# Performance work log

Hardware: AMD Instinct MI355X
Metric: run time of the kernel (lower is better)

Reference implementation:

```python
import functools
import jax, jax.numpy as jnp
from jax import lax
import numpy as np

D_MODEL = 1024
BATCH = 4
SEQ = 4096
DEPTH = 2
DEC_BATCH = 32
DEC_SEQ = 8
PAST_LEN = 8192
PAGE_SIZE = 128

CONV_DIM = D_MODEL // 4
CONV_W = 3
HG_WIDTH = D_MODEL // 4
HG_HEADS = 4
HG_DK = HG_WIDTH // HG_HEADS
HG_DV = HG_WIDTH // HG_HEADS
HG_CHUNK = 64
ATT_WIDTH = D_MODEL // 2
HEAD_DIM = 64
N_HEADS = ATT_WIDTH // HEAD_DIM
N_KV = 4
KV_WIDTH = N_KV * HEAD_DIM
IDX_HEADS = 8
IDX_DIM = 32
TOPK_MAX = 256
Q_BLOCK = 128
MIX_WIDTH = CONV_DIM + HG_WIDTH + ATT_WIDTH
N_MEM = 256
X_HEADS = 4
X_HEAD_DIM = 128
X_WIDTH = X_HEADS * X_HEAD_DIM
D_FF = 4 * D_MODEL
ROPE_THETA = 10000.0
LN_EPS = 1e-5
DN_ALPHA = (2 * DEPTH) ** 0.25
DN_BETA = (8 * DEPTH) ** -0.25
SPLIT_SIZES = (CONV_DIM, CONV_DIM, CONV_DIM, HG_WIDTH, HG_WIDTH, HG_WIDTH, HG_WIDTH,
               ATT_WIDTH, KV_WIDTH, KV_WIDTH, IDX_HEADS * IDX_DIM, IDX_DIM, IDX_HEADS)
SPLIT_POINTS = tuple(int(s) for s in np.cumsum(SPLIT_SIZES)[:-1])
N_IN = sum(SPLIT_SIZES)


F32 = jnp.float32


def layer_norm(x, g, b):
    xf = x.astype(F32)
    mu = xf.mean(-1, keepdims=True)
    var = jnp.square(xf - mu).mean(-1, keepdims=True)
    return ((xf - mu) * lax.rsqrt(var + LN_EPS) * g.astype(F32) + b.astype(F32)).astype(x.dtype)


def rope(x, pos):
    half = x.shape[-1] // 2
    inv = ROPE_THETA ** (-jnp.arange(half, dtype=F32) / half)
    ang = pos.astype(F32)[:, None] * inv[None, :]
    cos, sin = jnp.cos(ang)[:, None, :], jnp.sin(ang)[:, None, :]
    x1, x2 = x[..., :half].astype(F32), x[..., half:].astype(F32)
    return jnp.concatenate([x1 * cos - x2 * sin, x2 * cos + x1 * sin], axis=-1).astype(x.dtype)


def short_gated_conv(h, bg, cg, w_conv, buf):
    u = cg * h
    ext = jnp.concatenate([buf.astype(u.dtype), u], axis=1)
    L = u.shape[1]
    y = sum(w_conv[j] * ext[:, j:j + L] for j in range(CONV_W))
    return bg * y, ext[:, ext.shape[1] - (CONV_W - 1):]


def hgrn_lower_bounds(logits):
    p = jax.nn.softmax(logits.astype(F32), axis=0)
    c = jnp.cumsum(p, axis=0)
    return c - c[0:1]


def hgrn2_chunked(q, k, v, logf, s0):
    B, L, H, DK = q.shape
    C = HG_CHUNK if L % HG_CHUNK == 0 else L
    n = L // C
    def chunks(a):
        return a.reshape(B, n, C, H, a.shape[-1]).transpose(1, 0, 3, 2, 4).astype(F32)
    causal = jnp.tril(jnp.ones((C, C), bool))[:, :, None]
    def step(S, inp):
        qi, ki, vi, gi = inp
        b = jnp.cumsum(gi, axis=2)
        inter = jnp.einsum('bhtk,bhkv->bhtv', qi * jnp.exp(b), S)
        diff = b[:, :, :, None, :] - b[:, :, None, :, :]
        decay = jnp.exp(jnp.where(causal, diff, -jnp.inf))
        att = jnp.einsum('bhtk,bhtsk,bhsk->bhts', qi, decay, ki)
        intra = jnp.einsum('bhts,bhsv->bhtv', att, vi)
        bC = b[:, :, -1:, :]
        S_new = jnp.exp(bC[:, :, 0, :])[..., None] * S + jnp.einsum('bhsk,bhsv->bhkv', ki * jnp.exp(bC - b), vi)
        return S_new, inter + intra
    S, o = lax.scan(step, s0.astype(F32), (chunks(q), chunks(k), chunks(v), chunks(logf)))
    o = o.transpose(1, 0, 3, 2, 4).reshape(B, L, H, v.shape[-1])
    return o, S


def index_scores(qi, ki, wi):
    dots = jnp.einsum('bthd,bsd->bths', qi.astype(F32), ki.astype(F32))
    return jnp.einsum('bth,bths->bts', wi.astype(F32), jax.nn.relu(dots))


def sparse_attend(q, kg, vg, ok):
    B, T = q.shape[:2]
    qg = q.reshape(B, T, N_KV, N_HEADS // N_KV, HEAD_DIM).astype(F32)
    s = jnp.einsum('btngd,btknd->btngk', qg, kg.astype(F32)) * (HEAD_DIM ** -0.5)
    s = jnp.where(ok[:, :, None, None, :], s, -jnp.inf)
    p = jax.nn.softmax(s, axis=-1)
    o = jnp.einsum('btngk,btknd->btngd', p, vg.astype(F32))
    return o.reshape(B, T, N_HEADS, HEAD_DIM).astype(q.dtype)


def take_rows(a, idx):
    return jax.vmap(lambda aa, ii: aa[ii])(a, idx)


def dsa_prompt(q, k, v, qi, ki, wi):
    B, T = q.shape[:2]
    ksel = min(TOPK_MAX, T // 4)
    key_pos = jnp.arange(T)
    def block(i):
        t0 = i * Q_BLOCK
        sl = lambda a: lax.dynamic_slice_in_dim(a, t0, Q_BLOCK, axis=1)
        qpos = t0 + jnp.arange(Q_BLOCK)
        score = index_scores(sl(qi), ki, sl(wi))
        score = jnp.where(key_pos[None, None, :] <= qpos[None, :, None], score, -jnp.inf)
        _, idx = lax.top_k(score, ksel)
        ok = idx <= qpos[None, :, None]
        return sparse_attend(sl(q), take_rows(k, idx), take_rows(v, idx), ok)
    out = lax.map(block, jnp.arange(T // Q_BLOCK))
    return jnp.moveaxis(out, 0, 1).reshape(B, T, N_HEADS, HEAD_DIM)


def dsa_sample(q, k, v, qi, ki, wi, cache_k, cache_v, cache_kidx, page_table, layer):
    DB, T = q.shape[:2]
    page = cache_k.shape[2]
    past = page_table.shape[1] * page
    L = past + T
    ksel = min(TOPK_MAX, L // 4)
    ki_past = cache_kidx[layer, page_table].reshape(DB, past, IDX_DIM)
    ki_all = jnp.concatenate([ki_past.astype(ki.dtype), ki], axis=1)
    qpos = past + jnp.arange(T)
    score = index_scores(qi, ki_all, wi)
    score = jnp.where(jnp.arange(L)[None, None, :] <= qpos[None, :, None], score, -jnp.inf)
    _, idx = lax.top_k(score, ksel)
    ok = idx <= qpos[None, :, None]
    is_new = (idx >= past)[..., None, None]
    pidx = jnp.minimum(idx, past - 1)
    phys = jax.vmap(lambda pt, j: pt[j])(page_table, pidx // page)
    off = pidx % page
    nidx = jnp.clip(idx - past, 0, T - 1)
    kg = jnp.where(is_new, take_rows(k, nidx), cache_k[layer, phys, off].astype(k.dtype))
    vg = jnp.where(is_new, take_rows(v, nidx), cache_v[layer, phys, off].astype(v.dtype))
    return sparse_attend(q, kg, vg, ok)


def token_mixer(x, pos, w_in_l, w_conv_l, lb_l, hg_norm_l, w_out_l, conv_buf, hg_s0, attend):
    B, L, _ = x.shape
    z = x @ w_in_l
    (c_h, c_b, c_c, g_q, g_f, g_i, g_g, a_q, a_k, a_v, a_qi, a_ki, a_w) = jnp.split(z, SPLIT_POINTS, axis=-1)
    y_conv, conv_state = short_gated_conv(c_h, c_b, c_c, w_conv_l, conv_buf)
    sig = jax.nn.sigmoid(g_f.astype(F32))
    f = lb_l + (1.0 - lb_l) * sig
    kk = (1.0 - lb_l) * (1.0 - sig)
    heads = lambda a: a.reshape(B, L, HG_HEADS, a.shape[-1] // HG_HEADS)
    o_hg, hg_state = hgrn2_chunked(heads(g_q), heads(kk), heads(g_i), heads(jnp.log(f)), hg_s0)
    o_hg = o_hg * lax.rsqrt(jnp.mean(jnp.square(o_hg), -1, keepdims=True) + LN_EPS)
    o_hg = o_hg * hg_norm_l.astype(F32).reshape(HG_HEADS, HG_DV)
    y_hg = (o_hg.reshape(B, L, HG_WIDTH) * jax.nn.sigmoid(g_g.astype(F32))).astype(x.dtype)
    q = rope(a_q.reshape(B, L, N_HEADS, HEAD_DIM), pos)
    k = rope(a_k.reshape(B, L, N_KV, HEAD_DIM), pos)
    v = a_v.reshape(B, L, N_KV, HEAD_DIM)
    qi = rope(a_qi.reshape(B, L, IDX_HEADS, IDX_DIM), pos) * (IDX_DIM ** -0.5)
    ki = rope(a_ki[:, :, None, :], pos)[:, :, 0, :]
    wi = a_w * (IDX_HEADS ** -0.5)
    y_att = attend(q, k, v, qi, ki, wi).reshape(B, L, ATT_WIDTH)
    y = jnp.concatenate([y_conv, y_hg, y_att.astype(x.dtype)], axis=-1) @ w_out_l
    return y, conv_state, hg_state, k, v, ki


def cross_and_ffn(h, mk, mv, w_xq_l, w_xo_l, g2, b2, w_up_l, w_down_l, g3, b3):
    B, T, _ = h.shape
    q = (h @ w_xq_l).reshape(B, T, X_HEADS, X_HEAD_DIM)
    s = jnp.einsum('bthd,bmhd->bhtm', q.astype(F32), mk.astype(F32)) * (X_HEAD_DIM ** -0.5)
    p = jax.nn.softmax(s, axis=-1)
    o = jnp.einsum('bhtm,bmhd->bthd', p, mv.astype(F32)).reshape(B, T, X_WIDTH).astype(h.dtype)
    h = layer_norm(DN_ALPHA * h + o @ w_xo_l, g2, b2)
    u = jax.nn.relu(h @ w_up_l)
    return layer_norm(DN_ALPHA * h + (u * u) @ w_down_l, g3, b3)


def setup_inputs(seed: int = 0) -> dict:
    key = jax.random.key(seed)
    ks = iter(jax.random.split(key, 40))
    nrm = lambda shape, scale=1.0: jax.random.normal(next(ks), shape, F32) * scale
    n_pages = PAST_LEN // PAGE_SIZE
    n_phys = (DEC_BATCH * n_pages * 5) // 4
    page_table = jax.random.permutation(next(ks), n_phys)[:DEC_BATCH * n_pages]
    page_table = page_table.reshape(DEC_BATCH, n_pages).astype(jnp.int32)
    return {
        'x_prompt': nrm((BATCH, SEQ, D_MODEL)),
        'x_sample': nrm((DEC_BATCH, DEC_SEQ, D_MODEL)),
        'cache_k': nrm((DEPTH, n_phys, PAGE_SIZE, N_KV, HEAD_DIM)),
        'cache_v': nrm((DEPTH, n_phys, PAGE_SIZE, N_KV, HEAD_DIM)),
        'cache_kidx': nrm((DEPTH, n_phys, PAGE_SIZE, IDX_DIM)),
        'state_hgrn': nrm((DEPTH, DEC_BATCH, HG_HEADS, HG_DK, HG_DV), 0.5),
        'state_conv': nrm((DEPTH, DEC_BATCH, CONV_W - 1, CONV_DIM)),
        'cache_mem_k': nrm((DEPTH, DEC_BATCH, N_MEM, X_HEADS, X_HEAD_DIM)),
        'cache_mem_v': nrm((DEPTH, DEC_BATCH, N_MEM, X_HEADS, X_HEAD_DIM)),
        'page_table': page_table,
        'mem_prompt': nrm((BATCH, N_MEM, D_MODEL)),
        'w_in': nrm((DEPTH, D_MODEL, N_IN), D_MODEL ** -0.5),
        'w_conv': nrm((DEPTH, CONV_W, CONV_DIM), CONV_W ** -0.5),
        'hg_lb_logits': nrm((DEPTH, HG_WIDTH), 0.5),
        'hg_norm': 1.0 + nrm((DEPTH, HG_WIDTH), 0.02),
        'w_out': nrm((DEPTH, MIX_WIDTH, D_MODEL), DN_BETA * MIX_WIDTH ** -0.5),
        'ln1_g': 1.0 + nrm((DEPTH, D_MODEL), 0.02),
        'ln1_b': nrm((DEPTH, D_MODEL), 0.02),
        'w_xq': nrm((DEPTH, D_MODEL, X_WIDTH), D_MODEL ** -0.5),
        'w_xk': nrm((DEPTH, D_MODEL, X_WIDTH), D_MODEL ** -0.5),
        'w_xv': nrm((DEPTH, D_MODEL, X_WIDTH), D_MODEL ** -0.5),
        'w_xo': nrm((DEPTH, X_WIDTH, D_MODEL), DN_BETA * X_WIDTH ** -0.5),
        'ln2_g': 1.0 + nrm((DEPTH, D_MODEL), 0.02),
        'ln2_b': nrm((DEPTH, D_MODEL), 0.02),
        'w_up': nrm((DEPTH, D_MODEL, D_FF), D_MODEL ** -0.5),
        'w_down': nrm((DEPTH, D_FF, D_MODEL), DN_BETA * D_FF ** -0.5),
        'ln3_g': 1.0 + nrm((DEPTH, D_MODEL), 0.02),
        'ln3_b': nrm((DEPTH, D_MODEL), 0.02),
    }


def reference(x_prompt, x_sample, cache_k, cache_v, cache_kidx, state_hgrn, state_conv, cache_mem_k, cache_mem_v,
              page_table, mem_prompt, w_in, w_conv, hg_lb_logits, hg_norm, w_out, ln1_g, ln1_b,
# ... rest of the reference not shown
```

## Files before the change

kernel.hip:

```cpp
#include <hip/hip_runtime.h>
#include <cstdio>
#include <cstring>
#include <cmath>
#include <cstdint>
#include <cstddef>
#ifdef HOST_SIM
#define HD inline
#else
#define HD __device__ __forceinline__
#endif

#ifndef CFG_BATCH
#define CFG_BATCH 4
#endif
#ifndef CFG_SEQ
#define CFG_SEQ 4096
#endif
#ifndef CFG_DEC_BATCH
#define CFG_DEC_BATCH 32
#endif
#ifndef CFG_PAST
#define CFG_PAST 8192
#endif
namespace nb {
constexpr int D = 1024, DEPTH = 2, BATCH = CFG_BATCH, SEQ = CFG_SEQ, DEC_BATCH = CFG_DEC_BATCH, DEC_SEQ = 8, PAST = CFG_PAST, PAGE = 128;
constexpr int NPAGES = PAST / PAGE, NPHYS = (DEC_BATCH * NPAGES * 5) / 4;
constexpr int CONVD = 256, HGW = 256, HGH = 4, HDK = 64, ATTW = 512, HD_ = 64, NH = 8, NKV = 4, KVW = 256, IH = 8, IDD = 32, TOPK = 256;
constexpr int NIN = 3112;
constexpr int C_H = 0, C_B = 256, C_C = 512, G_Q = 768, G_F = 1024, G_I = 1280, G_G = 1536, A_Q = 1792, A_K = 2304, A_V = 2560, A_QI = 2816, A_KI = 3072, A_W = 3104;
constexpr int NMEM = 256, XH = 4, XHD = 128, XW = 512, DFF = 4096;
constexpr int MP = BATCH * SEQ, MS = DEC_BATCH * DEC_SEQ;
constexpr int KSEL_P = (SEQ / 4 < TOPK) ? SEQ / 4 : TOPK;
constexpr int KSEL_S = ((PAST + DEC_SEQ) / 4 < TOPK) ? (PAST + DEC_SEQ) / 4 : TOPK;
constexpr float LN_EPS = 1e-5f;
constexpr float DN_ALPHA = 1.41421356237309515f;
constexpr size_t O_YP = 0, O_YS = O_YP + (size_t)MP * D, O_KP = O_YS + (size_t)MS * D, O_VP = O_KP + (size_t)DEPTH * MP * KVW, O_KIP = O_VP + (size_t)DEPTH * MP * KVW,
                 O_KS = O_KIP + (size_t)DEPTH * MP * IDD, O_VS = O_KS + (size_t)DEPTH * MS * KVW, O_KIS = O_VS + (size_t)DEPTH * MS * KVW,
                 O_HGP = O_KIS + (size_t)DEPTH * MS * IDD, O_HGS = O_HGP + (size_t)DEPTH * BATCH * HGH * 4096, O_CVP = O_HGS + (size_t)DEPTH * DEC_BATCH * HGH * 4096,
                 O_CVS = O_CVP + (size_t)DEPTH * BATCH * 2 * CONVD, O_MKP = O_CVS + (size_t)DEPTH * DEC_BATCH * 2 * CONVD, O_MVP = O_MKP + (size_t)DEPTH * BATCH * NMEM * XW,
                 O_END = O_MVP + (size_t)DEPTH * BATCH * NMEM * XW;

struct Grp {
    int NB, L, M, pos0, ksel, is_sample, layer, LK;
    const float* X;
    float* Z;
    float* F;
    float* KK;
    float* AQ;
    float* AK;
    float* AV;
    float* QI;
    float* KI;
    float* WI;
    float* OHG;
    float* YCAT;
    float* SC;
    float* THR; int* TIDX; int* SEL; int* NSEL;
    float* P;
    float* Y;
    float* H1; float* H2; float* XO;
    float* QX;
    float* PX;
    float* OX;
    float* UU;
    const float* MK; const float* MV;
    float* hg_state_out; const float* hg_state_in;
    float* conv_out; const float* conv_in;
    const float *cache_k, *cache_v, *cache_kidx; const int* page_table;
    const float* rope_c; const float* rope_s;
    const float *w_conv, *lb, *hg_norm, *ln1g, *ln1b, *ln2g, *ln2b, *ln3g, *ln3b;
};

HD float sigmoidf_(float x) { return 1.0f / (1.0f + expf(-x)); }

struct GemmEl { const float* A; const float* W; float* C; int M, N, K; int act;
    HD void operator()(long i) const { const int row = (int)(i / N), col = (int)(i % N); const float* a = A + (size_t)row * K; float acc = 0.f;
        for (int k = 0; k < K; ++k) acc = fmaf(a[k], W[(size_t)k * N + col], acc);
        if (act == 1) { acc = acc > 0.f ? acc : 0.f; acc = acc * acc; }
        C[(size_t)row * N + col] = acc; } };

struct RopeTab { float* c; float* s;
    HD void operator()(long i) const { const int p = (int)(i / 32), j = (int)(i % 32); const double pos = p < SEQ ? (double)p : (double)(PAST + (p - SEQ));
        const double inv = pow(10000.0, -(double)j / 32.0), ang = pos * inv; c[i] = (float)cos(ang); s[i] = (float)sin(ang); } };

struct LowerB { const float* logits; float* lb;
    HD void operator()(long i) const { const int c = (int)i; const float l0 = logits[c], l1 = logits[256 + c]; const float m = l0 > l1 ? l0 : l1;
        const float e0 = expf(l0 - m), e1 = expf(l1 - m); lb[c] = 0.f; lb[256 + c] = e1 / (e0 + e1); } };

struct PostConv { Grp g;
    HD float u(int b, int t, int c) const { if (t >= 0) { const float* z = g.Z + (size_t)(b * g.L + t) * NIN; return z[C_C + c] * z[C_H + c]; }
        return g.conv_in ? g.conv_in[((size_t)b * 2 + (t + 2)) * CONVD + c] : 0.f; }
    HD void operator()(long i) const { const int row = (int)(i / CONVD), c = (int)(i % CONVD), b = row / g.L, t = row % g.L;
        const float y = g.w_conv[0 * CONVD + c] * u(b, t - 2, c) + g.w_conv[1 * CONVD + c] * u(b, t - 1, c) + g.w_conv[2 * CONVD + c] * u(b, t, c);
        g.YCAT[(size_t)row * D + c] = g.Z[(size_t)row * NIN + C_B + c] * y;
        if (t >= g.L - 2) g.conv_out[((size_t)b * 2 + (t - (g.L - 2))) * CONVD + c] = u(b, t, c); } };

struct PostGate { Grp g;
    HD void operator()(long i) const { const int row = (int)(i / HGW), c = (int)(i % HGW); const float sg = sigmoidf_(g.Z[(size_t)row * NIN + G_F + c]); const float lb = g.lb[c];
        g.F[i] = lb + (1.f - lb) * sg; g.KK[i] = (1.f - lb) * (1.f - sg); } };

struct PostRope { Grp g;
    HD void operator()(long i) const { const int row = (int)(i / 792); int p = (int)(i % 792); const int t = row % g.L; const float* z = g.Z + (size_t)row * NIN;
        const float* rc = g.rope_c + (size_t)((g.is_sample ? SEQ : 0) + t) * 32; const float* rs = g.rope_s + (size_t)((g.is_sample ? SEQ : 0) + t) * 32;
        if (p < 256) { const int h = p / 32, j = p % 32; const float x1 = z[A_Q + h * 64 + j], x2 = z[A_Q + h * 64 + 32 + j], c = rc[j], s = rs[j];
            g.AQ[(size_t)row * 512 + h * 64 + j] = x1 * c - x2 * s; g.AQ[(size_t)row * 512 + h * 64 + 32 + j] = x2 * c + x1 * s; return; } p -= 256;
        if (p < 128) { const int h = p / 32, j = p % 32; const float x1 = z[A_K + h * 64 + j], x2 = z[A_K + h * 64 + 32 + j], c = rc[j], s = rs[j];
            g.AK[(size_t)row * 256 + h * 64 + j] = x1 * c - x2 * s; g.AK[(size_t)row * 256 + h * 64 + 32 + j] = x2 * c + x1 * s; return; } p -= 128;
        if (p < 256) { g.AV[(size_t)row * 256 + p] = z[A_V + p]; return; } p -= 256;
        if (p < 128) { const int h = p / 16, j = p % 16; const float x1 = z[A_QI + h * 32 + j], x2 = z[A_QI + h * 32 + 16 + j], c = rc[2 * j], s = rs[2 * j]; const float sc = 0.17677669529663687f;
            g.QI[(size_t)row * 256 + h * 32 + j] = (x1 * c - x2 * s) * sc; g.QI[(size_t)row * 256 + h * 32 + 16 + j] = (x2 * c + x1 * s) * sc; return; } p -= 128;
        if (p < 16) { const int j = p; const float x1 = z[A_KI + j], x2 = z[A_KI + 16 + j], c = rc[2 * j], s = rs[2 * j];
            g.KI[(size_t)row * 32 + j] = x1 * c - x2 * s; g.KI[(size_t)row * 32 + 16 + j] = x2 * c + x1 * s; return; } p -= 16;
        g.WI[(size_t)row * 8 + p] = z[A_W + p] * 0.35355339059327373f; } };

struct HgrnSeq { Grp g;
    HD void operator()(long i) const { const int v = (int)(i % 64), h = (int)((i / 64) % HGH), b = (int)(i / (64 * HGH)); float S[64];
#pragma unroll
        for (int k = 0; k < 64; ++k) S[k] = g.hg_state_in ? g.hg_state_in[(((size_t)b * HGH + h) * 64 + k) * 64 + v] : 0.f;
        for (int t = 0; t < g.L; ++t) { const size_t row = (size_t)b * g.L + t; const float* z = g.Z + row * NIN; const float* f = g.F + row * HGW + h * 64; const float* kk = g.KK + row * HGW + h * 64; const float vv = z[G_I + h * 64 + v]; float o = 0.f;
#pragma unroll
            for (int k = 0; k < 64; ++k) { S[k] = f[k] * S[k] + kk[k] * vv; o = fmaf(z[G_Q + h * 64 + k], S[k], o); }
            g.OHG[row * HGW + h * 64 + v] = o; }
#pragma unroll
        for (int k = 0; k < 64; ++k) g.hg_state_out[(((size_t)b * HGH + h) * 64 + k) * 64 + v] = S[k]; } };

struct HgrnNorm { Grp g;
    HD void operator()(long i) const { const int row = (int)(i / HGW), c = (int)(i % HGW), h = c / 64; const float* o = g.OHG + (size_t)row * HGW + h * 64; float ss = 0.f;
        for (int k = 0; k < 64; ++k) ss = fmaf(o[k], o[k], ss);
        const float r = 1.0f / sqrtf(ss * (1.f / 64.f) + LN_EPS);
        g.YCAT[(size_t)row * D + 256 + c] = o[c % 64] * r * g.hg_norm[c] * sigmoidf_(g.Z[(size_t)row * NIN + G_G + c]); } };

HD const float* ki_row(const Grp& g, int b, int s) {
    if (!g.is_sample) return g.KI + ((size_t)b * g.L + s) * IDD;
    if (s < PAST) { const int pg = g.page_table[b * NPAGES + s / PAGE]; return g.cache_kidx + ((size_t)pg * PAGE + s % PAGE) * IDD; }
    return g.KI + ((size_t)b * g.L + (s - PAST)) * IDD; }
HD const float* k_row(const Grp& g, int b, int s) {
    if (!g.is_sample) return g.AK + ((size_t)b * g.L + s) * KVW;
    if (s < PAST) { const int pg = g.page_table[b * NPAGES + s / PAGE]; return g.cache_k + ((size_t)pg * PAGE + s % PAGE) * KVW; }
    return g.AK + ((size_t)b * g.L + (s - PAST)) * KVW; }
HD const float* v_row(const Grp& g, int b, int s) {
    if (!g.is_sample) return g.AV + ((size_t)b * g.L + s) * KVW;
    if (s < PAST) { const int pg = g.page_table[b * NPAGES + s / PAGE]; return g.cache_v + ((size_t)pg * PAGE + s % PAGE) * KVW; }
    return g.AV + ((size_t)b * g.L + (s - PAST)) * KVW; }

struct IdxScore { Grp g;
    HD void operator()(long i) const { const int row = (int)(i / g.LK), s = (int)(i % g.LK), b = row / g.L, t = row % g.L; const int qpos = g.pos0 + t;
        if (s > qpos) return;
        const float* k = ki_row(g, b, s); const float* q = g.QI + (size_t)row * 256; const float* w = g.WI + (size_t)row * 8; float sc = 0.f;
        for (int h = 0; h < IH; ++h) { float d = 0.f; for (int e = 0; e < IDD; ++e) d = fmaf(q[h * IDD + e], k[e], d); sc = fmaf(w[h], d > 0.f ? d : 0.f, sc); }
        g.SC[(size_t)row * g.LK + s] = sc; } };

HD unsigned fkey(float x) { unsigned u; if (x == 0.f) x = 0.f;
#ifdef HOST_SIM
    __builtin_memcpy(&u, &x, 4);
#else
    u = __float_as_uint(x);
#endif
    if (u == 0x80000000u) u = 0u; return (u & 0x80000000u) ? ~u : (u | 0x80000000u); }
HD float fkey_inv(unsigned k) { unsigned u = (k & 0x80000000u) ? (k & 0x7fffffffu) : ~k; float x;
#ifdef HOST_SIM
    __builtin_memcpy(&x, &u, 4);
#else
    x = __uint_as_float(u);
#endif
    return x; }

struct TopK { Grp g;
    HD void operator()(long i) const { const int row = (int)i, t = row % g.L; const int nv = g.pos0 + t + 1; const float* sc = g.SC + (size_t)row * g.LK; int* sel = g.SEL + (size_t)row * TOPK;
        if (nv <= g.ksel) { for (int s = 0; s < nv; ++s) sel[s] = s; g.NSEL[row] = nv; return; }
        unsigned K = 0u;
        for (int bit = 31; bit >= 0; --bit) { const unsigned cand = K | (1u << bit); int cnt = 0; for (int s = 0; s < nv; ++s) cnt += (fkey(sc[s]) >= cand) ? 1 : 0; if (cnt >= g.ksel) K = cand; }
        int cgt = 0; for (int s = 0; s < nv; ++s) cgt += (fkey(sc[s]) > K) ? 1 : 0;
        int r = g.ksel - cgt, n = 0;
        for (int s = 0; s < nv; ++s) { const unsigned k = fkey(sc[s]); if (k > K) sel[n++] = s; else if (k == K && r > 0) { sel[n++] = s; --r; } }
        g.NSEL[row] = n; } };

struct AttProb { Grp g;
    HD void operator()(long i) const { const int row = (int)(i / NH), h = (int)(i % NH), b = row / g.L, n = h / 2; const int ns = g.NSEL[row]; const int* sel = g.SEL + (size_t)row * TOPK;
        float* p = g.P + ((size_t)row * NH + h) * TOPK; const float* q = g.AQ + (size_t)row * 512 + h * 64; float mx = -INFINITY;
        for (int j = 0; j < ns; ++j) { const float* k = k_row(g, b, sel[j]) + n * 64; float d = 0.f; for (int e = 0; e < 64; ++e) d = fmaf(q[e], k[e], d); d *= 0.125f; p[j] = d; mx = d > mx ? d : mx; }
        float sum = 0.f; for (int j = 0; j < ns; ++j) { const float e = expf(p[j] - mx); p[j] = e; sum += e; }
        const float inv = 1.f / sum; for (int j = 0; j < ns; ++j) p[j] *= inv; } };

struct AttOut { Grp g;
    HD void operator()(long i) const { const int row = (int)(i / 512), c = (int)(i % 512), h = c / 64, d = c % 64, b = row / g.L, n = h / 2; const int ns = g.NSEL[row]; const int* sel = g.SEL + (size_t)row * TOPK;
        const float* p = g.P + ((size_t)row * NH + h) * TOPK; float o = 0.f;
        for (int j = 0; j < ns; ++j) o = fmaf(p[j], v_row(g, b, sel[j])[n * 64 + d], o);
        g.YCAT[(size_t)row * D + 512 + c] = o; } };

struct LnRes { const float* base; const float* y; const float* gam; const float* bet; float* out; int M, pad;
    HD void operator()(long i) const { const size_t o = (size_t)i * D; float s = 0.f; for (int c = 0; c < D; ++c) s += DN_ALPHA * base[o + c] + y[o + c];
        const float mu = s * (1.f / D); float q = 0.f; for (int c = 0; c < D; ++c) { const float d = DN_ALPHA * base[o + c] + y[o + c] - mu; q = fmaf(d, d, q); }
        const float r = 1.0f / sqrtf(q * (1.f / D) + LN_EPS); for (int c = 0; c < D; ++c) out[o + c] = (DN_ALPHA * base[o + c] + y[o + c] - mu) * r * gam[c] + bet[c]; } };

struct XProb { Grp g;
    HD void operator()(long i) const { const int row = (int)(i / XH), h = (int)(i % XH), b = row / g.L; const float* q = g.QX + (size_t)row * XW + h * XHD; float* p = g.PX + ((size_t)row * XH + h) * NMEM; float mx = -INFINITY;
        for (int m = 0; m < NMEM; ++m) { const float* k = g.MK + ((size_t)b * NMEM + m) * XW + h * XHD; float d = 0.f; for (int e = 0; e < XHD; ++e) d = fmaf(q[e], k[e], d); d *= 0.08838834764831845f; p[m] = d; mx = d > mx ? d : mx; }
        float sum = 0.f; for (int m = 0; m < NMEM; ++m) { const float e = expf(p[m] - mx); p[m] = e; sum += e; }
        const float inv = 1.f / sum; for (int m = 0; m < NMEM; ++m) p[m] *= inv; } };

struct XOut { Grp g;
    HD void operator()(long i) const { const int row = (int)(i / XW), c = (int)(i % XW), h = c / XHD, b = row / g.L; const float* p = g.PX + ((size_t)row * XH + h) * NMEM; float o = 0.f;
        for (int m = 0; m < NMEM; ++m) o = fmaf(p[m], g.MV[((size_t)b * NMEM + m) * XW + c], o);
        g.OX[(size_t)row * XW + c] = o; } };

struct CopyF { const float* src; float* dst; HD void operator()(long i) const { dst[i] = src[i]; } };
}
#include <cstring>
namespace nb {
struct Bump { char* p; size_t used; void* take(size_t bytes) { void* r = p + used; used += (bytes + 255) & ~(size_t)255; return r; } };

template <class Runner>
void forward(Runner& R, void* const* d_in, float* out, void* ws, size_t ws_size) {
    const float* x_prompt = (const float*)d_in[0]; const float* x_sample = (const float*)d_in[1];
    const float* cache_k = (const float*)d_in[2]; const float* cache_v = (const float*)d_in[3]; const float* cache_kidx = (const float*)d_in[4];
    const float* state_hgrn = (const float*)d_in[5]; const float* state_conv = (const float*)d_in[6];
    const float* cache_mem_k = (const float*)d_in[7]; const float* cache_mem_v = (const float*)d_in[8];
    const int* page_table = (const int*)d_in[9]; const float* mem_prompt = (const float*)d_in[10];
    const float* w_in = (const float*)d_in[11]; const float* w_conv = (const float*)d_in[12]; const float* hg_lb_logits = (const float*)d_in[13]; const float* hg_norm = (const float*)d_in[14];
    const float* w_out = (const float*)d_in[15]; const float* ln1_g = (const float*)d_in[16]; const float* ln1_b = (const float*)d_in[17];
    const float* w_xq = (const float*)d_in[18]; const float* w_xk = (const float*)d_in[19]; const float* w_xv = (const float*)d_in[20]; const float* w_xo = (const float*)d_in[21];
    const float* ln2_g = (const float*)d_in[22]; const float* ln2_b = (const float*)d_in[23]; const float* w_up = (const float*)d_in[24]; const float* w_down = (const float*)d_in[25];
    const float* ln3_g = (const float*)d_in[26]; const float* ln3_b = (const float*)d_in[27];

    Bump B{(char*)ws, 0};
    float* rope_c = (float*)B.take((size_t)(SEQ + 8) * 32 * 4); float* rope_s = (float*)B.take((size_t)(SEQ + 8) * 32 * 4);
    float* lb = (float*)B.take(DEPTH * 256 * 4);
    Grp G[2]; memset(G, 0, sizeof(G));
    for (int gi = 0; gi < 2; ++gi) { Grp& g = G[gi]; g.is_sample = gi; g.NB = gi ? DEC_BATCH : BATCH; g.L = gi ? DEC_SEQ : SEQ; g.M = g.NB * g.L; g.pos0 = gi ? PAST : 0; g.ksel = gi ? KSEL_S : KSEL_P; g.LK = gi ? PAST + DEC_SEQ : SEQ;
        const size_t M = g.M;
        g.Z = (float*)B.take(M * NIN * 4); g.F = (float*)B.take(M * 256 * 4); g.KK = (float*)B.take(M * 256 * 4); g.AQ = (float*)B.take(M * 512 * 4); g.QI = (float*)B.take(M * 256 * 4); g.WI = (float*)B.take(M * 8 * 4);
        g.OHG = (float*)B.take(M * 256 * 4); g.YCAT = (float*)B.take(M * D * 4); g.SC = (float*)B.take(M * g.LK * 4); g.SEL = (int*)B.take(M * TOPK * 4); g.NSEL = (int*)B.take(M * 4);
        g.P = (float*)B.take(M * NH * TOPK * 4); g.Y = (float*)B.take(M * D * 4); g.H1 = (float*)B.take(M * D * 4); g.H2 = (float*)B.take(M * D * 4); g.XO = (float*)B.take(M * D * 4);
        g.QX = (float*)B.take(M * XW * 4); g.PX = (float*)B.take(M * XH * NMEM * 4); g.OX = (float*)B.take(M * XW * 4); g.UU = (float*)B.take(M * DFF * 4);
        g.THR = nullptr; g.TIDX = nullptr; g.rope_c = rope_c; g.rope_s = rope_s; g.page_table = page_table; }
    if (B.used > ws_size) { R.fail("workspace too small"); return; }
    float* xmid[2] = {G[0].XO, G[1].XO};

    R.run(RopeTab{rope_c, rope_s}, (long)(SEQ + 8) * 32);
    R.run(LowerB{hg_lb_logits, lb}, 256);
    for (int l = 0; l < DEPTH; ++l) {
        float* mk = out + O_MKP + (size_t)l * BATCH * NMEM * XW; float* mv = out + O_MVP + (size_t)l * BATCH * NMEM * XW;
        R.gemm(GemmEl{mem_prompt, w_xk + (size_t)l * D * XW, mk, BATCH * NMEM, XW, D, 0});
        R.gemm(GemmEl{mem_prompt, w_xv + (size_t)l * D * XW, mv, BATCH * NMEM, XW, D, 0});
        for (int gi = 0; gi < 2; ++gi) { Grp g = G[gi]; const size_t M = g.M; g.layer = l;
            g.X = l == 0 ? (gi ? x_sample : x_prompt) : xmid[gi];
            g.XO = l == DEPTH - 1 ? out + (gi ? O_YS : O_YP) : xmid[gi];
            g.AK = out + (gi ? O_KS : O_KP) + (size_t)l * M * KVW; g.AV = out + (gi ? O_VS : O_VP) + (size_t)l * M * KVW; g.KI = out + (gi ? O_KIS : O_KIP) + (size_t)l * M * IDD;
            g.hg_state_out = out + (gi ? O_HGS : O_HGP) + (size_t)l * g.NB * HGH * 4096; g.hg_state_in = gi ? state_hgrn + (size_t)l * DEC_BATCH * HGH * 4096 : nullptr;
            g.conv_out = out + (gi ? O_CVS : O_CVP) + (size_t)l * g.NB * 2 * CONVD; g.conv_in = gi ? state_conv + (size_t)l * DEC_BATCH * 2 * CONVD : nullptr;
            g.cache_k = cache_k + (size_t)l * NPHYS * PAGE * KVW; g.cache_v = cache_v + (size_t)l * NPHYS * PAGE * KVW; g.cache_kidx = cache_kidx + (size_t)l * NPHYS * PAGE * IDD;
            g.MK = gi ? cache_mem_k + (size_t)l * DEC_BATCH * NMEM * XW : mk; g.MV = gi ? cache_mem_v + (size_t)l * DEC_BATCH * NMEM * XW : mv;
            g.w_conv = w_conv + (size_t)l * 3 * CONVD; g.lb = lb + l * 256; g.hg_norm = hg_norm + l * 256;
            g.ln1g = ln1_g + l * D; g.ln1b = ln1_b + l * D; g.ln2g = ln2_g + l * D; g.ln2b = ln2_b + l * D; g.ln3g = ln3_g + l * D; g.ln3b = ln3_b + l * D;
            R.gemm(GemmEl{g.X, w_in + (size_t)l * D * NIN, g.Z, g.M, NIN, D, 0});
            R.run(PostConv{g}, (long)M * CONVD);
            R.run(PostGate{g}, (long)M * HGW);
            R.run(PostRope{g}, (long)M * 792);
            R.run(HgrnSeq{g}, (long)g.NB * HGH * 64);
            R.run(HgrnNorm{g}, (long)M * HGW);
            R.run(IdxScore{g}, (long)M * g.LK);
            R.run(TopK{g}, (long)M);
            R.run(AttProb{g}, (long)M * NH);
            R.run(AttOut{g}, (long)M * 512);
            R.gemm(GemmEl{g.YCAT, w_out + (size_t)l * D * D, g.Y, g.M, D, D, 0});
            R.run(LnRes{g.X, g.Y, g.ln1g, g.ln1b, g.H1, g.M, 0}, (long)M);
            R.gemm(GemmEl{g.H1, w_xq + (size_t)l * D * XW, g.QX, g.M, XW, D, 0});
            R.run(XProb{g}, (long)M * XH);
            R.run(XOut{g}, (long)M * XW);
            R.gemm(GemmEl{g.OX, w_xo + (size_t)l * XW * D, g.Y, g.M, D, XW, 0});
            R.run(LnRes{g.H1, g.Y, g.ln2g, g.ln2b, g.H2, g.M, 0}, (long)M);
            R.gemm(GemmEl{g.H2, w_up + (size_t)l * D * DFF, g.UU, g.M, DFF, D, 1});
            R.gemm(GemmEl{g.UU, w_down + (size_t)l * DFF * D, g.Y, g.M, D, DFF, 0});
            R.run(LnRes{g.H2, g.Y, g.ln3g, g.ln3b, g.XO, g.M, 0}, (long)M);
        }
    }
}
}
template <class F> __global__ void __launch_bounds__(256) k_run(F f, long n) {
    for (long i = (long)blockIdx.x * blockDim.x + threadIdx.x; i < n; i += (long)gridDim.x * blockDim.x) f(i);
}
struct GpuRunner { hipStream_t stream;
    template <class F> void run(const F& f, long n) { long blocks = (n + 255) / 256; if (blocks > 262144) blocks = 262144; if (blocks < 1) blocks = 1; hipLaunchKernelGGL(k_run<F>, dim3((unsigned)blocks), dim3(256), 0, stream, f, n); }
    void gemm(const nb::GemmEl& g) { run(g, (long)g.M * g.N); }
    void fail(const char* m) { fprintf(stderr, "kernel_launch: %s\n", m); }
};
extern "C" void kernel_launch(void* const* d_in, const int* in_sizes, int n_in, void* d_out, int out_size, void* d_ws, size_t ws_size, hipStream_t stream) {
    if (n_in != 28 || (size_t)out_size != nb::O_END) { fprintf(stderr, "kernel_launch: unexpected shapes n_in=%d out=%d\n", n_in, out_size); return; }
    GpuRunner R{stream}; nb::forward(R, d_in, (float*)d_out, d_ws, ws_size);
}
```

Baseline: 365.9 ms.

## Fuse all stage launches into one persistent megakernel with grid barriers

Replaces the sequence of separate kernel launches with a single persistent kernel (one block per CU, 512 threads) that runs every stage through a grid-stride loop and separates stages with a hierarchical per-XCD atomic grid barrier. The aim is to remove the launch overhead and the tail gaps between the many small stages. In exchange, every stage now runs on a much smaller fixed grid (CU count × 512 threads) instead of up to 262144 blocks of 256, so the heavy naive GEMMs and score stages lose parallelism. The spin-based barrier also carries deadlock and timeout risk and reserves a large, unused LDS allocation.

```diff
diff --git a/kernel.hip b/kernel.hip
--- a/kernel.hip
+++ b/kernel.hip
@@ -6,8 +6,10 @@
 #include <cstddef>
 #ifdef HOST_SIM
 #define HD inline
+#define HDF inline
 #else
 #define HD __device__ __forceinline__
+#define HDF __host__ __device__ __forceinline__
 #endif
 
 #ifndef CFG_BATCH
@@ -206,86 +208,170 @@
 
 struct CopyF { const float* src; float* dst; HD void operator()(long i) const { dst[i] = src[i]; } };
 }
+#define XB_TMO      128
+#define XB_XCNT(j)  (256  + 64 * (j))
+#define XB_XSUB(j)  (1280 + 64 * (j))
+#define XB_XGEN(j)  (2304 + 64 * (j))
+#define XB_TOP      3328
+#define XB_TOPGEN   3392
+#define XCD_BAR_WORDS 3456
+#ifndef XB_SPIN_CAP
+#define XB_SPIN_CAP (1u << 22)
+#endif
+#define LAS __attribute__((address_space(3)))
+__device__ __forceinline__ unsigned xb_ld(unsigned* p)              { return __hip_atomic_load(p, __ATOMIC_RELAXED, __HIP_MEMORY_SCOPE_AGENT); }
+__device__ __forceinline__ unsigned xb_add(unsigned* p, unsigned v) { return __hip_atomic_fetch_add(p, v, __ATOMIC_RELAXED, __HIP_MEMORY_SCOPE_AGENT); }
+__device__ __forceinline__ unsigned xb_xcc_id() { return (unsigned)__builtin_amdgcn_s_getreg((3 << 11) | 20) & 0xFu; }
+#define XB_SPIN(cond, bar) do { unsigned _sp = 0; while (cond) { __builtin_amdgcn_s_sleep(1); \
+    if ((++_sp & 255u) == 0u) { if (xb_ld(&(bar)[XB_TMO])) break; if (_sp > XB_SPIN_CAP) { atomicAdd(&(bar)[XB_TMO], 1u); break; } } } } while (0)
+struct XcdBarrier { unsigned* bar; unsigned x; volatile LAS unsigned* st; };
+__device__ __forceinline__ XcdBarrier xcd_barrier_post(unsigned* bar, volatile LAS unsigned* st) {
+    XcdBarrier b; b.bar = bar; b.x = xb_xcc_id(); b.st = st;
+    if (threadIdx.x == 0) (void)xb_add(&bar[XB_XCNT(b.x)], 1u);
+    return b;
+}
+__device__ __forceinline__ void xcd_barrier_complete(unsigned* bar, unsigned x, unsigned& nloc, unsigned& nx) {
+    const unsigned G = gridDim.x * gridDim.y * gridDim.z;
+    unsigned sum, cnt, mine, sp = 0u;
+    for (;;) {
+        sum = 0u; cnt = 0u; mine = 0u;
+#pragma unroll
+        for (unsigned j = 0; j < 16; ++j) { const unsigned c = xb_ld(&bar[XB_XCNT(j)]); sum += c; cnt += (c > 0u) ? 1u : 0u; mine = (j == x) ? c : mine; }
+        if (sum == G) break;
+        __builtin_amdgcn_s_sleep(1);
+        if ((++sp & 255u) == 0u) { if (xb_ld(&bar[XB_TMO])) break; if (sp > XB_SPIN_CAP) { atomicAdd(&bar[XB_TMO], 1u); break; } }
+    }
+    nloc = mine > 0u ? mine : 1u; nx = cnt > 0u ? cnt : 1u;
+}
+__device__ __forceinline__ void xcd_barrier(const XcdBarrier& b) {
+    asm volatile("s_waitcnt vmcnt(0)" ::: "memory");
+    __syncthreads();
+    if (threadIdx.x == 0) {
+        unsigned* bar = b.bar;
+        __builtin_amdgcn_s_waitcnt(0);
+        unsigned nloc = b.st[0], nx = b.st[1];
+        if (nloc == 0u) { xcd_barrier_complete(bar, b.x, nloc, nx); b.st[0] = nloc; b.st[1] = nx; }
+        const unsigned old = xb_add(&bar[XB_XSUB(b.x)], 1u);
+        const unsigned gen = old / nloc;
+        if (old + 1u == (gen + 1u) * nloc) {
+            __builtin_amdgcn_fence(__ATOMIC_RELEASE, "agent");
+            asm volatile("s_waitcnt vmcnt(0)" ::: "memory");
+            const unsigned og = xb_add(&bar[XB_TOP], 1u);
+            const unsigned tg = og / nx;
+            if (og + 1u == (tg + 1u) * nx) xb_add(&bar[XB_TOPGEN], 1u);
+            else XB_SPIN(xb_ld(&bar[XB_TOPGEN]) == tg, bar);
+            __builtin_amdgcn_fence(__ATOMIC_ACQUIRE, "agent");
+            xb_add(&bar[XB_XGEN(b.x)], 1u);
+            asm volatile("s_waitcnt vmcnt(0)" ::: "memory");
+        } else {
+            XB_SPIN(xb_ld(&bar[XB_XGEN(b.x)]) == gen, bar);
+            __builtin_amdgcn_fence(__ATOMIC_ACQUIRE, "agent");
+            asm volatile("s_waitcnt vmcnt(0)" ::: "memory");
+        }
+    }
+    __syncthreads();
+}
 #include <cstring>
 namespace nb {
-struct Bump { char* p; size_t used; void* take(size_t bytes) { void* r = p + used; used += (bytes + 255) & ~(size_t)255; return r; } };
-
-template <class Runner>
-void forward(Runner& R, void* const* d_in, float* out, void* ws, size_t ws_size) {
-    const float* x_prompt = (const float*)d_in[0]; const float* x_sample = (const float*)d_in[1];
-    const float* cache_k = (const float*)d_in[2]; const float* cache_v = (const float*)d_in[3]; const float* cache_kidx = (const float*)d_in[4];
-    const float* state_hgrn = (const float*)d_in[5]; const float* state_conv = (const float*)d_in[6];
-    const float* cache_mem_k = (const float*)d_in[7]; const float* cache_mem_v = (const float*)d_in[8];
-    const int* page_table = (const int*)d_in[9]; const float* mem_prompt = (const float*)d_in[10];
-    const float* w_in = (const float*)d_in[11]; const float* w_conv = (const float*)d_in[12]; const float* hg_lb_logits = (const float*)d_in[13]; const float* hg_norm = (const float*)d_in[14];
-    const float* w_out = (const float*)d_in[15]; const float* ln1_g = (const float*)d_in[16]; const float* ln1_b = (const float*)d_in[17];
-    const float* w_xq = (const float*)d_in[18]; const float* w_xk = (const float*)d_in[19]; const float* w_xv = (const float*)d_in[20]; const float* w_xo = (const float*)d_in[21];
-    const float* ln2_g = (const float*)d_in[22]; const float* ln2_b = (const float*)d_in[23]; const float* w_up = (const float*)d_in[24]; const float* w_down = (const float*)d_in[25];
-    const float* ln3_g = (const float*)d_in[26]; const float* ln3_b = (const float*)d_in[27];
-
-    Bump B{(char*)ws, 0};
-    float* rope_c = (float*)B.take((size_t)(SEQ + 8) * 32 * 4); float* rope_s = (float*)B.take((size_t)(SEQ + 8) * 32 * 4);
-    float* lb = (float*)B.take(DEPTH * 256 * 4);
-    Grp G[2]; memset(G, 0, sizeof(G));
-    for (int gi = 0; gi < 2; ++gi) { Grp& g = G[gi]; g.is_sample = gi; g.NB = gi ? DEC_BATCH : BATCH; g.L = gi ? DEC_SEQ : SEQ; g.M = g.NB * g.L; g.pos0 = gi ? PAST : 0; g.ksel = gi ? KSEL_S : KSEL_P; g.LK = gi ? PAST + DEC_SEQ : SEQ;
-        const size_t M = g.M;
-        g.Z = (float*)B.take(M * NIN * 4); g.F = (float*)B.take(M * 256 * 4); g.KK = (float*)B.take(M * 256 * 4); g.AQ = (float*)B.take(M * 512 * 4); g.QI = (float*)B.take(M * 256 * 4); g.WI = (float*)B.take(M * 8 * 4);
-        g.OHG = (float*)B.take(M * 256 * 4); g.YCAT = (float*)B.take(M * D * 4); g.SC = (float*)B.take(M * g.LK * 4); g.SEL = (int*)B.take(M * TOPK * 4); g.NSEL = (int*)B.take(M * 4);
-        g.P = (float*)B.take(M * NH * TOPK * 4); g.Y = (float*)B.take(M * D * 4); g.H1 = (float*)B.take(M * D * 4); g.H2 = (float*)B.take(M * D * 4); g.XO = (float*)B.take(M * D * 4);
-        g.QX = (float*)B.take(M * XW * 4); g.PX = (float*)B.take(M * XH * NMEM * 4); g.OX = (float*)B.take(M * XW * 4); g.UU = (float*)B.take(M * DFF * 4);
-        g.THR = nullptr; g.TIDX = nullptr; g.rope_c = rope_c; g.rope_s = rope_s; g.page_table = page_table; }
-    if (B.used > ws_size) { R.fail("workspace too small"); return; }
-    float* xmid[2] = {G[0].XO, G[1].XO};
-
-    R.run(RopeTab{rope_c, rope_s}, (long)(SEQ + 8) * 32);
-    R.run(LowerB{hg_lb_logits, lb}, 256);
-    for (int l = 0; l < DEPTH; ++l) {
-        float* mk = out + O_MKP + (size_t)l * BATCH * NMEM * XW; float* mv = out + O_MVP + (size_t)l * BATCH * NMEM * XW;
-        R.gemm(GemmEl{mem_prompt, w_xk + (size_t)l * D * XW, mk, BATCH * NMEM, XW, D, 0});
-        R.gemm(GemmEl{mem_prompt, w_xv + (size_t)l * D * XW, mv, BATCH * NMEM, XW, D, 0});
-        for (int gi = 0; gi < 2; ++gi) { Grp g = G[gi]; const size_t M = g.M; g.layer = l;
-            g.X = l == 0 ? (gi ? x_sample : x_prompt) : xmid[gi];
-            g.XO = l == DEPTH - 1 ? out + (gi ? O_YS : O_YP) : xmid[gi];
-            g.AK = out + (gi ? O_KS : O_KP) + (size_t)l * M * KVW; g.AV = out + (gi ? O_VS : O_VP) + (size_t)l * M * KVW; g.KI = out + (gi ? O_KIS : O_KIP) + (size_t)l * M * IDD;
-            g.hg_state_out = out + (gi ? O_HGS : O_HGP) + (size_t)l * g.NB * HGH * 4096; g.hg_state_in = gi ? state_hgrn + (size_t)l * DEC_BATCH * HGH * 4096 : nullptr;
-            g.conv_out = out + (gi ? O_CVS : O_CVP) + (size_t)l * g.NB * 2 * CONVD; g.conv_in = gi ? state_conv + (size_t)l * DEC_BATCH * 2 * CONVD : nullptr;
-            g.cache_k = cache_k + (size_t)l * NPHYS * PAGE * KVW; g.cache_v = cache_v + (size_t)l * NPHYS * PAGE * KVW; g.cache_kidx = cache_kidx + (size_t)l * NPHYS * PAGE * IDD;
-            g.MK = gi ? cache_mem_k + (size_t)l * DEC_BATCH * NMEM * XW : mk; g.MV = gi ? cache_mem_v + (size_t)l * DEC_BATCH * NMEM * XW : mv;
-            g.w_conv = w_conv + (size_t)l * 3 * CONVD; g.lb = lb + l * 256; g.hg_norm = hg_norm + l * 256;
-            g.ln1g = ln1_g + l * D; g.ln1b = ln1_b + l * D; g.ln2g = ln2_g + l * D; g.ln2b = ln2_b + l * D; g.ln3g = ln3_g + l * D; g.ln3b = ln3_b + l * D;
-            R.gemm(GemmEl{g.X, w_in + (size_t)l * D * NIN, g.Z, g.M, NIN, D, 0});
-            R.run(PostConv{g}, (long)M * CONVD);
-            R.run(PostGate{g}, (long)M * HGW);
-            R.run(PostRope{g}, (long)M * 792);
-            R.run(HgrnSeq{g}, (long)g.NB * HGH * 64);
-            R.run(HgrnNorm{g}, (long)M * HGW);
-            R.run(IdxScore{g}, (long)M * g.LK);
-            R.run(TopK{g}, (long)M);
-            R.run(AttProb{g}, (long)M * NH);
-            R.run(AttOut{g}, (long)M * 512);
-            R.gemm(GemmEl{g.YCAT, w_out + (size_t)l * D * D, g.Y, g.M, D, D, 0});
-            R.run(LnRes{g.X, g.Y, g.ln1g, g.ln1b, g.H1, g.M, 0}, (long)M);
-            R.gemm(GemmEl{g.H1, w_xq + (size_t)l * D * XW, g.QX, g.M, XW, D, 0});
-            R.run(XProb{g}, (long)M * XH);
-            R.run(XOut{g}, (long)M * XW);
-            R.gemm(GemmEl{g.OX, w_xo + (size_t)l * XW * D, g.Y, g.M, D, XW, 0});
-            R.run(LnRes{g.H1, g.Y, g.ln2g, g.ln2b, g.H2, g.M, 0}, (long)M);
-            R.gemm(GemmEl{g.H2, w_up + (size_t)l * D * DFF, g.UU, g.M, DFF, D, 1});
-            R.gemm(GemmEl{g.UU, w_down + (size_t)l * DFF * D, g.Y, g.M, D, DFF, 0});
-            R.run(LnRes{g.H2, g.Y, g.ln3g, g.ln3b, g.XO, g.M, 0}, (long)M);
-        }
-    }
-}
-}
-template <class F> __global__ void __launch_bounds__(256) k_run(F f, long n) {
-    for (long i = (long)blockIdx.x * blockDim.x + threadIdx.x; i < n; i += (long)gridDim.x * blockDim.x) f(i);
-}
-struct GpuRunner { hipStream_t stream;
-    template <class F> void run(const F& f, long n) { long blocks = (n + 255) / 256; if (blocks > 262144) blocks = 262144; if (blocks < 1) blocks = 1; hipLaunchKernelGGL(k_run<F>, dim3((unsigned)blocks), dim3(256), 0, stream, f, n); }
-    void gemm(const nb::GemmEl& g) { run(g, (long)g.M * g.N); }
-    void fail(const char* m) { fprintf(stderr, "kernel_launch: %s\n", m); }
+struct Io { const float *x_prompt, *x_sample, *cache_k, *cache_v, *cache_kidx, *state_hgrn, *state_conv, *cache_mem_k, *cache_mem_v; const int* page_table; const float *mem_prompt, *w_in, *w_conv, *hg_lb_logits, *hg_norm,
+            *w_out, *ln1_g, *ln1_b, *w_xq, *w_xk, *w_xv, *w_xo, *ln2_g, *ln2_b, *w_up, *w_down, *ln3_g, *ln3_b; float* out; char* ws; size_t ws_size; };
+HDF Io make_io(void* const* d_in, float* out, void* ws, size_t ws_size) { Io io;
+    io.x_prompt = (const float*)d_in[0]; io.x_sample = (const float*)d_in[1]; io.cache_k = (const float*)d_in[2]; io.cache_v = (const float*)d_in[3]; io.cache_kidx = (const float*)d_in[4];
+    io.state_hgrn = (const float*)d_in[5]; io.state_conv = (const float*)d_in[6]; io.cache_mem_k = (const float*)d_in[7]; io.cache_mem_v = (const float*)d_in[8]; io.page_table = (const int*)d_in[9];
+    io.mem_prompt = (const float*)d_in[10]; io.w_in = (const float*)d_in[11]; io.w_conv = (const float*)d_in[12]; io.hg_lb_logits = (const float*)d_in[13]; io.hg_norm = (const float*)d_in[14];
+    io.w_out = (const float*)d_in[15]; io.ln1_g = (const float*)d_in[16]; io.ln1_b = (const float*)d_in[17]; io.w_xq = (const float*)d_in[18]; io.w_xk = (const float*)d_in[19]; io.w_xv = (const float*)d_in[20];
+    io.w_xo = (const float*)d_in[21]; io.ln2_g = (const float*)d_in[22]; io.ln2_b = (const float*)d_in[23]; io.w_up = (const float*)d_in[24]; io.w_down = (const float*)d_in[25]; io.ln3_g = (const float*)d_in[26];
+    io.ln3_b = (const float*)d_in[27]; io.out = out; io.ws = (char*)ws; io.ws_size = ws_size; return io; }
+struct Bump { char* p; size_t used; HDF void* take(size_t bytes) { void* r = p + used; used += (bytes + 255) & ~(size_t)255; return r; } };
+struct Shared { float *rope_c, *rope_s, *lb; };
+HDF void alloc_grp(Grp& g, Bump& B, int gi) {
+    g.is_sample = gi; g.NB = gi ? DEC_BATCH : BATCH; g.L = gi ? DEC_SEQ : SEQ; g.M = g.NB * g.L; g.pos0 = gi ? PAST : 0; g.ksel = gi ? KSEL_S : KSEL_P; g.LK = gi ? PAST + DEC_SEQ : SEQ; g.layer = 0;
+    const size_t M = g.M;
+    g.Z = (float*)B.take(M * NIN * 4); g.F = (float*)B.take(M * 256 * 4); g.KK = (float*)B.take(M * 256 * 4); g.AQ = (float*)B.take(M * 512 * 4); g.QI = (float*)B.take(M * 256 * 4); g.WI = (float*)B.take(M * 8 * 4);
+    g.OHG = (float*)B.take(M * 256 * 4); g.YCAT = (float*)B.take(M * D * 4); g.SC = (float*)B.take(M * g.LK * 4); g.SEL = (int*)B.take(M * TOPK * 4); g.NSEL = (int*)B.take(M * 4);
+    g.P = (float*)B.take(M * NH * TOPK * 4); g.Y = (float*)B.take(M * D * 4); g.H1 = (float*)B.take(M * D * 4); g.H2 = (float*)B.take(M * D * 4); g.XO = (float*)B.take(M * D * 4);
+    g.QX = (float*)B.take(M * XW * 4); g.PX = (float*)B.take(M * XH * NMEM * 4); g.OX = (float*)B.take(M * XW * 4); g.UU = (float*)B.take(M * DFF * 4);
+    g.THR = nullptr; g.TIDX = nullptr; }
+HDF Grp build_grp(const Io& io, int l, int gi, Shared& sh, size_t& used) {
+    Bump B{io.ws, 0}; sh.rope_c = (float*)B.take((size_t)(SEQ + 8) * 32 * 4); sh.rope_s = (float*)B.take((size_t)(SEQ + 8) * 32 * 4); sh.lb = (float*)B.take(DEPTH * 256 * 4);
+    Grp g0, g1; alloc_grp(g0, B, 0); alloc_grp(g1, B, 1); used = B.used;
+    Grp g = gi ? g1 : g0; float* xmid = g.XO; float* out = io.out; const size_t M = g.M; g.layer = l;
+    g.rope_c = sh.rope_c; g.rope_s = sh.rope_s; g.page_table = io.page_table;
+    g.X = l == 0 ? (gi ? io.x_sample : io.x_prompt) : xmid;
+    g.XO = l == DEPTH - 1 ? out + (gi ? O_YS : O_YP) : xmid;
+    g.AK = out + (gi ? O_KS : O_KP) + (size_t)l * M * KVW; g.AV = out + (gi ? O_VS : O_VP) + (size_t)l * M * KVW; g.KI = out + (gi ? O_KIS : O_KIP) + (size_t)l * M * IDD;
+    g.hg_state_out = out + (gi ? O_HGS : O_HGP) + (size_t)l * g.NB * HGH * 4096; g.hg_state_in = gi ? io.state_hgrn + (size_t)l * DEC_BATCH * HGH * 4096 : nullptr;
+    g.conv_out = out + (gi ? O_CVS : O_CVP) + (size_t)l * g.NB * 2 * CONVD; g.conv_in = gi ? io.state_conv + (size_t)l * DEC_BATCH * 2 * CONVD : nullptr;
+    g.cache_k = io.cache_k + (size_t)l * NPHYS * PAGE * KVW; g.cache_v = io.cache_v + (size_t)l * NPHYS * PAGE * KVW; g.cache_kidx = io.cache_kidx + (size_t)l * NPHYS * PAGE * IDD;
+    float* mk = out + O_MKP + (size_t)l * BATCH * NMEM * XW; float* mv = out + O_MVP + (size_t)l * BATCH * NMEM * XW;
+    g.MK = gi ? io.cache_mem_k + (size_t)l * DEC_BATCH * NMEM * XW : mk; g.MV = gi ? io.cache_mem_v + (size_t)l * DEC_BATCH * NMEM * XW : mv;
+    g.w_conv = io.w_conv + (size_t)l * 3 * CONVD; g.lb = sh.lb + l * 256; g.hg_norm = io.hg_norm + l * 256;
+    g.ln1g = io.ln1_g + l * D; g.ln1b = io.ln1_b + l * D; g.ln2g = io.ln2_g + l * D; g.ln2b = io.ln2_b + l * D; g.ln3g = io.ln3_g + l * D; g.ln3b = io.ln3_b + l * D;
+    return g; }
+
+template <int L_, int GI, class Runner> HDF void layer_group(Runner& R, const Io& io) {
+    Shared sh; size_t used; const Grp g = build_grp(io, L_, GI, sh, used); const size_t M = g.M; const int l = L_;
+    R.gemm(GemmEl{g.X, io.w_in + (size_t)l * D * NIN, g.Z, g.M, NIN, D, 0});
+    R.run(PostConv{g}, (long)M * CONVD);
+    R.run(PostGate{g}, (long)M * HGW);
+    R.run(PostRope{g}, (long)M * 792);
+    R.run(HgrnSeq{g}, (long)g.NB * HGH * 64);
+    R.run(HgrnNorm{g}, (long)M * HGW);
+    R.run(IdxScore{g}, (long)M * g.LK);
+    R.run(TopK{g}, (long)M);
+    R.run(AttProb{g}, (long)M * NH);
+    R.run(AttOut{g}, (long)M * 512);
+    R.gemm(GemmEl{g.YCAT, io.w_out + (size_t)l * D * D, g.Y, g.M, D, D, 0});
+    R.run(LnRes{g.X, g.Y, g.ln1g, g.ln1b, g.H1, g.M, 0}, (long)M);
+    R.gemm(GemmEl{g.H1, io.w_xq + (size_t)l * D * XW, g.QX, g.M, XW, D, 0});
+    R.run(XProb{g}, (long)M * XH);
+    R.run(XOut{g}, (long)M * XW);
+    R.gemm(GemmEl{g.OX, io.w_xo + (size_t)l * XW * D, g.Y, g.M, D, XW, 0});
+    R.run(LnRes{g.H1, g.Y, g.ln2g, g.ln2b, g.H2, g.M, 0}, (long)M);
+    R.gemm(GemmEl{g.H2, io.w_up + (size_t)l * D * DFF, g.UU, g.M, DFF, D, 1});
+    R.gemm(GemmEl{g.UU, io.w_down + (size_t)l * DFF * D, g.Y, g.M, D, DFF, 0});
+    R.run(LnRes{g.H2, g.Y, g.ln3g, g.ln3b, g.XO, g.M, 0}, (long)M);
+}
+template <int L_, class Runner> HDF void layer(Runner& R, const Io& io) {
+    float* mk = io.out + O_MKP + (size_t)L_ * BATCH * NMEM * XW; float* mv = io.out + O_MVP + (size_t)L_ * BATCH * NMEM * XW;
+    R.gemm(GemmEl{io.mem_prompt, io.w_xk + (size_t)L_ * D * XW, mk, BATCH * NMEM, XW, D, 0});
+    R.gemm(GemmEl{io.mem_prompt, io.w_xv + (size_t)L_ * D * XW, mv, BATCH * NMEM, XW, D, 0});
+    layer_group<L_, 0>(R, io); layer_group<L_, 1>(R, io);
+}
+template <class Runner> HDF void forward(Runner& R, const Io& io) {
+    Shared sh; size_t used; (void)build_grp(io, 0, 0, sh, used);
+    if (used > io.ws_size) { R.fail("workspace too small"); return; }
+    R.run(RopeTab{sh.rope_c, sh.rope_s}, (long)(SEQ + 8) * 32);
+    R.run(LowerB{io.hg_lb_logits, sh.lb}, 256);
+    layer<0>(R, io); layer<1>(R, io);
+}
+}
+constexpr int MK_THREADS = 512, MK_LDS_BYTES = 147456, CTL_BYTES = 65536;
+struct DevRunner { XcdBarrier bar; long gtid, gsize;
+    template <class F> __device__ __forceinline__ void run(const F& f, long n) { for (long i = gtid; i < n; i += gsize) f(i); xcd_barrier(bar); }
+    __device__ __forceinline__ void gemm(const nb::GemmEl& g) { run(g, (long)g.M * g.N); }
+    __device__ __forceinline__ void fail(const char*) {}
 };
+struct MegaArgs { nb::Io io; unsigned* bar; };
+__global__ void __launch_bounds__(MK_THREADS, 2) mega_fwd(MegaArgs a) {
+    extern __shared__ __attribute__((aligned(16))) unsigned char lds[];
+    volatile LAS unsigned* MISC = (volatile LAS unsigned*)((LAS unsigned char*)lds);
+    if (threadIdx.x < 4) MISC[threadIdx.x] = 0u;
+    __syncthreads();
+    DevRunner R; R.bar = xcd_barrier_post(a.bar, MISC); R.gtid = (long)blockIdx.x * MK_THREADS + threadIdx.x; R.gsize = (long)gridDim.x * MK_THREADS;
+    nb::forward(R, a.io);
+}
 extern "C" void kernel_launch(void* const* d_in, const int* in_sizes, int n_in, void* d_out, int out_size, void* d_ws, size_t ws_size, hipStream_t stream) {
     if (n_in != 28 || (size_t)out_size != nb::O_END) { fprintf(stderr, "kernel_launch: unexpected shapes n_in=%d out=%d\n", n_in, out_size); return; }
-    GpuRunner R{stream}; nb::forward(R, d_in, (float*)d_out, d_ws, ws_size);
-}
+    static int grid = 0;
+    if (grid == 0) { int dev = 0, cus = 0;
+        if (hipGetDevice(&dev) != hipSuccess || hipDeviceGetAttribute(&cus, hipDeviceAttributeMultiprocessorCount, dev) != hipSuccess) { fprintf(stderr, "kernel_launch: device query failed\n"); grid = -1; return; }
+        if (hipFuncSetAttribute((const void*)mega_fwd, hipFuncAttributeMaxDynamicSharedMemorySize, MK_LDS_BYTES) != hipSuccess) { fprintf(stderr, "kernel_launch: hipFuncSetAttribute failed\n"); grid = -1; return; }
+        int per_cu = 0; (void)hipOccupancyMaxActiveBlocksPerMultiprocessor(&per_cu, (const void*)mega_fwd, MK_THREADS, MK_LDS_BYTES); (void)hipGetLastError();
+        if (per_cu < 1) fprintf(stderr, "kernel_launch: occupancy query says %d\n", per_cu);
+        grid = cus; }
+    if (grid < 0) return;
+    (void)hipMemsetAsync(d_ws, 0, CTL_BYTES, stream);
+    MegaArgs a{}; a.io = nb::make_io(d_in, (float*)d_out, (char*)d_ws + CTL_BYTES, ws_size - CTL_BYTES); a.bar = (unsigned*)d_ws;
+    hipLaunchKernelGGL(mega_fwd, dim3(grid), dim3(MK_THREADS), MK_LDS_BYTES, stream, a);
+}
```

New measurement: 387.3 ms. 1.06x slower.
